# Kernel tuning notes

Measured on AMD Instinct MI355X. Metric: run time of the kernel, lower is better.

The kernel has to match this reference:

```python
"""Hybrid decoder layer: macaron SwiGLU -> parallel head groups (dilated sliding-window attention + mLSTM) -> macaron SwiGLU.

Inputs: x (BATCH, SEQ, D_MODEL) float32 plus per-layer parameters stacked on a leading DEPTH axis.
Output: (BATCH, SEQ, D_MODEL).

Per layer:
  x = x + 1/2 * SwiGLU_1(RMSNorm(x))
  h = RMSNorm(x); P = h @ W_in   (one combined projection, columns partitioned among head groups)
    attention group (8 heads x 64): QK-norm, ALiBi, LongNet mixture of dilated causal windows
        (128,1),(512,4),(2048,16); keys gathered by stride, branches merged by softmax denominators
    mLSTM group (4 heads x 128): causal short conv + SiLU on q/k, exponential input gate,
        sigmoid forget gate, stabilised chunkwise-parallel matrix memory, sigmoid output gate
  per-head RMSNorm of each group output (learned gains), concatenation, W_out; x = x + out
  x = x + 1/2 * SwiGLU_2(RMSNorm(x))
"""
import jax, jax.numpy as jnp
from jax import lax
import numpy as np

D_MODEL = 1024
BATCH = 16
SEQ = 2048
DEPTH = 1

D_MIX = D_MODEL
ATTN_WIDTH = D_MIX // 2
ATTN_HEADS = 8
ATTN_HEAD_DIM = ATTN_WIDTH // ATTN_HEADS
MLSTM_WIDTH = D_MIX - ATTN_WIDTH
MLSTM_HEADS = 4
MLSTM_HEAD_DIM = MLSTM_WIDTH // MLSTM_HEADS
DILATED_CONFIGS = ((128, 1), (512, 4), (2048, 16))
ATTN_BLOCK = 128
MLSTM_CHUNK = 64
CONV_WIDTH = 4
D_FF = ((8 * D_MODEL // 3) + 127) // 128 * 128
NORM_EPS = 1e-6
D_IN = 3 * ATTN_WIDTH + 4 * MLSTM_WIDTH + 2 * MLSTM_HEADS
SPLIT_POINTS = (ATTN_WIDTH, 2 * ATTN_WIDTH, 3 * ATTN_WIDTH,
                3 * ATTN_WIDTH + MLSTM_WIDTH, 3 * ATTN_WIDTH + 2 * MLSTM_WIDTH,
                3 * ATTN_WIDTH + 3 * MLSTM_WIDTH, 3 * ATTN_WIDTH + 4 * MLSTM_WIDTH,
                3 * ATTN_WIDTH + 4 * MLSTM_WIDTH + MLSTM_HEADS)


def rmsnorm(x, w):
    xf = x.astype(jnp.float32)
    y = xf * lax.rsqrt(jnp.mean(xf * xf, axis=-1, keepdims=True) + NORM_EPS)
    return (y * w.astype(jnp.float32)).astype(x.dtype)


def swiglu(x, w_gate, w_up, w_down):
    return (jax.nn.silu(x @ w_gate) * (x @ w_up)) @ w_down


def alibi_slopes(n_heads):
    h = np.arange(1, n_heads + 1, dtype=np.float32)
    return jnp.asarray(2.0 ** (-8.0 * h / n_heads), dtype=jnp.float32)


def split_heads(t, n_heads):
    B, S, _ = t.shape
    return t.reshape(B, S, n_heads, -1).transpose(0, 2, 1, 3)


def merge_heads(t):
    B, H, S, dh = t.shape
    return t.transpose(0, 2, 1, 3).reshape(B, S, H * dh)


def dilated_branch(q, k, v, slopes, window, dilation):
    """Causal dilated window: query t attends to t - j*dilation, j = 0..window/dilation.
    q, k, v: (B, H, S, hd) float32. Returns output (B, H, S, hd) and log-denominator (B, H, S)."""
    B, H, S, hd = q.shape
    blk = ATTN_BLOCK
    n_steps = window // dilation
    assert n_steps <= blk
    L = S // dilation
    nb = -(-L // blk)
    Lp = nb * blk

    def residues(t):
        return t.reshape(B, H, L, dilation, hd).transpose(0, 1, 3, 2, 4)

    qb = jnp.pad(residues(q), ((0, 0), (0, 0), (0, 0), (0, Lp - L), (0, 0)))
    qb = qb.reshape(B, H, dilation, nb, blk, hd)

    def key_blocks(t):
        tp = jnp.pad(residues(t), ((0, 0), (0, 0), (0, 0), (blk, Lp - L), (0, 0)))
        tp = tp.reshape(B, H, dilation, nb + 1, blk, hd)
        return jnp.concatenate([tp[:, :, :, :-1], tp[:, :, :, 1:]], axis=4)

    kb, vb = key_blocks(k), key_blocks(v)
    steps = np.arange(blk)[:, None] + blk - np.arange(2 * blk)[None, :]
    band = (steps >= 0) & (steps <= n_steps)
    exists = (np.arange(nb)[:, None, None] > 0) | (np.arange(2 * blk)[None, None, :] >= blk)
    mask = jnp.asarray(band[None] & exists)
    dist = jnp.asarray((steps * dilation).astype(np.float32))
    s = jnp.einsum('bhrnqd,bhrnkd->bhrnqk', qb, kb)
    s = s - slopes.reshape(H, 1, 1, 1, 1) * dist
    s = jnp.where(mask, s, -jnp.inf)
    m = jnp.max(s, axis=-1, keepdims=True)
    p = jnp.exp(s - m)
    denom = jnp.sum(p, axis=-1, keepdims=True)
    o = jnp.einsum('bhrnqk,bhrnkd->bhrnqd', p, vb) / denom
    lse = (m + jnp.log(denom))[..., 0]
    o = o.reshape(B, H, dilation, Lp, hd)[:, :, :, :L].transpose(0, 1, 3, 2, 4).reshape(B, H, S, hd)
    lse = lse.reshape(B, H, dilation, Lp)[:, :, :, :L].transpose(0, 1, 3, 2).reshape(B, H, S)
    return o, lse


def dilated_attention(q, k, v):
    """LongNet mixture of dilations: branch outputs weighted by their softmax denominators."""
    slopes = alibi_slopes(q.shape[1])
    outs, lses = [], []
    for window, dilation in DILATED_CONFIGS:
        o, lse = dilated_branch(q, k, v, slopes, window, dilation)
        outs.append(o)
        lses.append(lse)
    w = jax.nn.softmax(jnp.stack(lses, axis=0), axis=0)
    return jnp.einsum('gbhs,gbhsd->bhsd', w, jnp.stack(outs, axis=0))


def causal_dwconv(x, w, b):
    K = w.shape[0]
    S = x.shape[1]
    xp = jnp.pad(x, ((0, 0), (K - 1, 0), (0, 0)))
    y = b
    for j in range(K):
        y = y + xp[:, j:j + S] * w[j]
    return y


def mlstm_chunkwise(q, k, v, i_pre, f_pre):
    """Stabilised chunkwise-parallel mLSTM.
    q, k, v: (B, H, S, dh) float32; i_pre, f_pre: (B, H, S) gate pre-activations.
    C_t = f_t C_{t-1} + i_t k_t v_t^T, n_t = f_t n_{t-1} + i_t k_t,
    h_t = q_t C_t / max(|q_t . n_t|, 1), i_t = exp(i_pre), f_t = sigmoid(f_pre)."""
    B, H, S, dh = q.shape
    L = MLSTM_CHUNK
    nc = S // L
    logf = jax.nn.log_sigmoid(f_pre)

    def chunks(t):
        t = t.reshape((B, H, nc, L) + t.shape[3:])
        return jnp.moveaxis(t, 2, 0)

    causal = jnp.asarray(np.tril(np.ones((L, L), dtype=bool)))

    def step(carry, inp):
        C, n, m = carry
        qc, kc, vc, ic, lfc = inp
        b = jnp.cumsum(lfc, axis=-1)
        D = b[..., :, None] - b[..., None, :] + ic[..., None, :]
        D = jnp.where(causal, D, -jnp.inf)
        g = b + m[..., None]
        m_row = jnp.maximum(g, jnp.max(D, axis=-1))
        Dw = jnp.exp(D - m_row[..., None])
        gw = jnp.exp(g - m_row)
        sc = jnp.einsum('bhtd,bhsd->bhts', qc, kc) * Dw
        num = gw[..., None] * jnp.einsum('bhtd,bhde->bhte', qc, C) + jnp.einsum('bhts,bhse->bhte', sc, vc)
        den = gw * jnp.einsum('bhtd,bhd->bht', qc, n) + jnp.sum(sc, axis=-1)
        h = num / jnp.maximum(jnp.abs(den), jnp.exp(-m_row))[..., None]
        bL = b[..., -1]
        a = bL[..., None] - b + ic
        m_new = jnp.maximum(bL + m, jnp.max(a, axis=-1))
        decay = jnp.exp(bL + m - m_new)
        w = jnp.exp(a - m_new[..., None])
        C_new = decay[..., None, None] * C + jnp.einsum('bhs,bhsd,bhse->bhde', w, kc, vc)
        n_new = decay[..., None] * n + jnp.einsum('bhs,bhsd->bhd', w, kc)
        return (C_new, n_new, m_new), h

    init = (jnp.zeros((B, H, dh, dh), jnp.float32), jnp.zeros((B, H, dh), jnp.float32),
            jnp.zeros((B, H), jnp.float32))
    _, hs = lax.scan(step, init, (chunks(q), chunks(k), chunks(v), chunks(i_pre), chunks(logf)))
    return jnp.moveaxis(hs, 0, 2).reshape(B, H, S, dh)


def head_rmsnorm(t, w):
    return t * lax.rsqrt(jnp.mean(t * t, axis=-1, keepdims=True) + NORM_EPS) * w


def hybrid_mixer(h, w_in, q_norm_w, k_norm_w, conv_w, conv_b, i_bias, f_bias,
                 attn_out_gain, mlstm_out_gain, w_out):
    dtype = h.dtype
    proj = (h @ w_in).astype(jnp.float32)
    qa, ka, va, qm, km, vm, om, ig, fg = jnp.split(proj, SPLIT_POINTS, axis=-1)

    scale = ATTN_HEAD_DIM ** -0.5
    qa = head_rmsnorm(split_heads(qa, ATTN_HEADS), q_norm_w.astype(jnp.float32)) * scale
    ka = head_rmsnorm(split_heads(ka, ATTN_HEADS), k_norm_w.astype(jnp.float32))
    va = split_heads(va, ATTN_HEADS)
    attn = dilated_attention(qa, ka, va)
    attn = head_rmsnorm(attn, attn_out_gain.astype(jnp.float32).reshape(ATTN_HEADS, 1, ATTN_HEAD_DIM))

    qk = jax.nn.silu(causal_dwconv(jnp.concatenate([qm, km], axis=-1),
                                   conv_w.astype(jnp.float32), conv_b.astype(jnp.float32)))
    qm, km = jnp.split(qk, 2, axis=-1)
    qm = split_heads(qm, MLSTM_HEADS)
    km = split_heads(km, MLSTM_HEADS) * (MLSTM_HEAD_DIM ** -0.5)
    vm = split_heads(vm, MLSTM_HEADS)
    i_pre = (ig + i_bias.astype(jnp.float32)).transpose(0, 2, 1)
    f_pre = (fg + f_bias.astype(jnp.float32)).transpose(0, 2, 1)
    hm = mlstm_chunkwise(qm, km, vm, i_pre, f_pre)
    hm = jax.nn.sigmoid(split_heads(om, MLSTM_HEADS)) * hm
    hm = head_rmsnorm(hm, mlstm_out_gain.astype(jnp.float32).reshape(MLSTM_HEADS, 1, MLSTM_HEAD_DIM))

    y = jnp.concatenate([merge_heads(attn), merge_heads(hm)], axis=-1).astype(dtype)
    return y @ w_out


def setup_inputs(seed: int = 0) -> dict:
    key = jax.random.key(seed)
    ks = jax.random.split(key, 24)
    f32 = jnp.float32

    def normal(k, shape, scale):
        return jax.random.normal(k, shape, f32) * scale

    def gain(k, shape):
        return 1.0 + 0.05 * jax.random.normal(k, shape, f32)

    f_bias = (jnp.linspace(3.0, 6.0, MLSTM_HEADS, dtype=f32)[None, :]
              + 0.1 * jax.random.normal(ks[12], (DEPTH, MLSTM_HEADS), f32))
    return {
        "x": jax.random.normal(ks[0], (BATCH, SEQ, D_MODEL), f32),
        "ffn1_norm_w": gain(ks[1], (DEPTH, D_MODEL)),
        "ffn1_w_gate": normal(ks[2], (DEPTH, D_MODEL, D_FF), D_MODEL ** -0.5),
        "ffn1_w_up": normal(ks[3], (DEPTH, D_MODEL, D_FF), D_MODEL ** -0.5),
        "ffn1_w_down": normal(ks[4], (DEPTH, D_FF, D_MODEL), D_FF ** -0.5),
        "mix_norm_w": gain(ks[5], (DEPTH, D_MODEL)),
        "w_in": normal(ks[6], (DEPTH, D_MODEL, D_IN), D_MODEL ** -0.5),
        "q_norm_w": gain(ks[7], (DEPTH, ATTN_HEAD_DIM)),
        "k_norm_w": gain(ks[8], (DEPTH, ATTN_HEAD_DIM)),
        "conv_w": normal(ks[9], (DEPTH, CONV_WIDTH, 2 * MLSTM_WIDTH), CONV_WIDTH ** -0.5),
        "conv_b": normal(ks[10], (DEPTH, 2 * MLSTM_WIDTH), 0.02),
        "i_bias": normal(ks[11], (DEPTH, MLSTM_HEADS), 0.1),
        "f_bias": f_bias,
        "attn_out_gain": gain(ks[13], (DEPTH, ATTN_WIDTH)),
        "mlstm_out_gain": gain(ks[14], (DEPTH, MLSTM_WIDTH)),
        "w_out": normal(ks[15], (DEPTH, D_MIX, D_MODEL), D_MIX ** -0.5),
        "ffn2_norm_w": gain(ks[16], (DEPTH, D_MODEL)),
        "ffn2_w_gate": normal(ks[17], (DEPTH, D_MODEL, D_FF), D_MODEL ** -0.5),
        "ffn2_w_up": normal(ks[18], (DEPTH, D_MODEL, D_FF), D_MODEL ** -0.5),
        "ffn2_w_down": normal(ks[19], (DEPTH, D_FF, D_MODEL), D_FF ** -0.5),
    }


def reference(x, ffn1_norm_w, ffn1_w_gate, ffn1_w_up, ffn1_w_down, mix_norm_w, w_in,
              q_norm_w, k_norm_w, conv_w, conv_b, i_bias, f_bias, attn_out_gain,
              mlstm_out_gain, w_out, ffn2_norm_w, ffn2_w_gate, ffn2_w_up, ffn2_w_down):
    for l in range(DEPTH):
        x = x + 0.5 * swiglu(rmsnorm(x, ffn1_norm_w[l]), ffn1_w_gate[l], ffn1_w_up[l], ffn1_w_down[l])
        x = x + hybrid_mixer(rmsnorm(x, mix_norm_w[l]), w_in[l], q_norm_w[l], k_norm_w[l],
                             conv_w[l], conv_b[l], i_bias[l], f_bias[l], attn_out_gain[l],
                             mlstm_out_gain[l], w_out[l])
        x = x + 0.5 * swiglu(rmsnorm(x, ffn2_norm_w[l]), ffn2_w_gate[l], ffn2_w_up[l], ffn2_w_down[l])
    return x
```

## Files before the change

### kernel.hip

```cpp
#include <hip/hip_runtime.h>
#include <hip/hip_cooperative_groups.h>
#include <cstdio>
#include <cstdint>
namespace cg = cooperative_groups;
#ifndef USE_NAIVE_ATTN
#define USE_NAIVE_ATTN 0
#endif
#ifndef USE_NAIVE_MLSTM
#define USE_NAIVE_MLSTM 0
#endif
#ifndef PROBE_DUP
#define PROBE_DUP 0
#endif
#ifndef REP0
#define REP0 1
#endif
#ifndef REP1
#define REP1 1
#endif
#ifndef REP3
#define REP3 1
#endif
#ifndef REP4A
#define REP4A 1
#endif
#ifndef REP4B
#define REP4B 1
#endif
#ifndef REP4C
#define REP4C 1
#endif
namespace pg8 {
#define PG8_LAS __attribute__((address_space(3)))
typedef unsigned short bf16_t;
typedef short bf16x8 __attribute__((ext_vector_type(8)));
typedef float f32x4 __attribute__((ext_vector_type(4)));
typedef unsigned u32x4 __attribute__((ext_vector_type(4)));
constexpr int BM = 256, BK = 64, HALF = 128, HTB = HALF * BK * 2  , STAGE_BYTES = 8 * HTB, NXCD = 8, WGM = 8;

__host__ __device__ __forceinline__ int lds_byte(int r, int c) { const int st = (r >> 4) * 2 + (c >> 5), rr = r & 15, cc = c & 31, ob = rr * 64 + cc * 2; return st * 1024 + (ob ^ (((ob >> 9) & 1) << 5)); }
__host__ __device__ __forceinline__ void stage_rc(int b, int& R, int& C) { const int st = b / 1024, sb = b % 1024, swz = sb ^ (((sb >> 9) & 1) << 5); R = (st >> 1) * 16 + swz / 64; C = (st & 1) * 32 + (swz % 64) / 2; }
__host__ __device__ __forceinline__ int perm32(int rho) { const int n = rho >> 4, i = rho & 15; return 8 * (i >> 2) + 4 * n + (i & 3); }

struct Unit { int pm, pn; };
struct Gemm { const bf16_t* A; const bf16_t* Bt; int M, N, K; };

struct StaticOrder {
    int nM, nN, nwg, G, c;
    __host__ __device__ void init(int M, int N, int G_, int c_) { nM = M / BM; nN = N / BM; nwg = nM * nN; G = G_; c = c_; }
    __host__ __device__ bool next(int i, Unit& u) const {
        const long L = (long)i * G + c; if (L >= nwg) return false;
        int wgid = (int)L; { const int q = nwg / NXCD, r = nwg % NXCD, xcd = wgid % NXCD, off = wgid / NXCD; wgid = (xcd < r ? xcd * (q + 1) : r * (q + 1) + (xcd - r) * q) + off; }
        const int nig = WGM * nN, gid = wgid / nig, fm = gid * WGM, gsz = (nM - fm) < WGM ? (nM - fm) : WGM;
        u.pm = fm + ((wgid % nig) % gsz); u.pn = (wgid % nig) / gsz; return true;
    }
    __device__ __forceinline__ void a_ready(const Unit&) const {}
    __device__ __forceinline__ void done(const Unit&) const {}
};

__device__ __forceinline__ unsigned cvt_pk_bf16(float lo, float hi) { unsigned r; asm volatile("v_cvt_pk_bf16_f32 %0, %1, %2" : "=v"(r) : "v"(lo), "v"(hi)); return r; }
typedef float f32x2 __attribute__((ext_vector_type(2)));
template <class Epi, class Sched, bool ALIGN_EPI = false, bool SP2 = false>
__device__ __forceinline__ void gemm_phase(PG8_LAS unsigned char* lds, const Gemm g, const Sched& S, const Epi& E) {
    int tid = threadIdx.x; asm volatile("" : "+v"(tid));
    const int wid = __builtin_amdgcn_readfirstlane(tid >> 6), lane = tid & 63, wr = wid >> 2, wc = wid & 3, fr = lane & 15, fq = lane >> 4;
    const int K = g.K, nt = K / BK;
    unsigned voffA[2], voffB[2];
#pragma unroll
    for (int i = 0; i < 2; ++i) { int R, C; stage_rc(tid * 16 + i * 8192, R, C); const int Rb = Epi::PERM ? ((R & ~31) + perm32(R & 31)) : R;
        voffA[i] = (unsigned)(R * K + C) * 2u; voffB[i] = (unsigned)(Rb * K + C) * 2u; }
    const size_t kstep = (size_t)(BK * 2);
    const size_t hstep = (size_t)HALF * K * 2;
    const size_t tstep = 2 * hstep;
    const unsigned ldsw = (unsigned)wid * 1024u;
    const int aoff = lds_byte(wr * 64 + fr, fq * 8), boff = lds_byte(wc * 32 + fr, fq * 8);
#define PG8_SA(b, h) (((b) * 2 + (h)) * HTB)
#define PG8_SB(b, h) ((4 + (b) * 2 + (h)) * HTB)
#define PG8_STAGE(bufoff, gbase, voff) do { _Pragma("unroll") for (int _i = 0; _i < 2; ++_i) \
        __builtin_amdgcn_global_load_lds((const unsigned*)((const char*)(gbase) + (voff)[_i]), (PG8_LAS unsigned*)(lds + (bufoff) + ldsw + _i * 8192), 16, 0, 0); } while (0)
#define PG8_LDA(dst, b, h) do { _Pragma("unroll") for (int m = 0; m < 4; ++m) _Pragma("unroll") for (int k = 0; k < 2; ++k) dst[m][k] = *(const PG8_LAS bf16x8*)(lds + PG8_SA(b, h) + aoff + m * 2048 + k * 1024); } while (0)
#define PG8_LDB(dst, b, h) do { _Pragma("unroll") for (int n = 0; n < 2; ++n) _Pragma("unroll") for (int k = 0; k < 2; ++k) dst[n][k] = *(const PG8_LAS bf16x8*)(lds + PG8_SB(b, h) + boff + n * 2048 + k * 1024); } while (0)
#define PG8_MMA(ai, bj, At, Bt) do { __builtin_amdgcn_s_setprio(1); _Pragma("unroll") for (int m = 0; m < 4; ++m) _Pragma("unroll") for (int n = 0; n < 2; ++n) _Pragma("unroll") for (int k = 0; k < 2; ++k) \
        acc[ai][bj][m][n] = __builtin_amdgcn_mfma_f32_16x16x32_bf16(Bt[n][k], At[m][k], acc[ai][bj][m][n], 0, 0, 0); __builtin_amdgcn_s_setprio(0); } while (0)
#define PG8_WAIT_V(n) asm volatile("s_waitcnt vmcnt(" #n ")" ::: "memory")
#define PG8_WAIT_L(n) asm volatile("s_waitcnt lgkmcnt(" #n ")" ::: "memory")
#define PG8_BAR __builtin_amdgcn_s_barrier()
#define PG8_SCHED __builtin_amdgcn_sched_barrier(0)
    Unit cur, nxt; int ui = 0;
    if (!S.next(0, cur)) return;
    f32x4 acc[2][2][4][2];
#pragma unroll
    for (int a = 0; a < 2; ++a)
#pragma unroll
        for (int b = 0; b < 2; ++b)
#pragma unroll
            for (int m = 0; m < 4; ++m)
#pragma unroll
                for (int n = 0; n < 2; ++n) acc[a][b][m][n] = (f32x4){0.f, 0.f, 0.f, 0.f};
    bf16x8 At[4][2], B0[2][2], B1[2][2];
    const char* cA = (const char*)g.A + (size_t)cur.pm * tstep; const char* cB = (const char*)g.Bt + (size_t)cur.pn * tstep;
    S.a_ready(cur);
    if constexpr (SP2) {
        PG8_STAGE(PG8_SB(0, 0), cB, voffB); PG8_STAGE(PG8_SB(0, 1), cB + hstep, voffB); PG8_STAGE(PG8_SA(0, 0), cA, voffA); PG8_STAGE(PG8_SA(0, 1), cA + hstep, voffA);
        if (wr == 1) PG8_BAR;
        PG8_WAIT_V(2); PG8_BAR;
        PG8_STAGE(PG8_SB(1, 0), cB + kstep, voffB); PG8_STAGE(PG8_SA(1, 0), cA + kstep, voffA); PG8_STAGE(PG8_SB(1, 1), cB + hstep + kstep, voffB);
        PG8_WAIT_V(6); PG8_BAR;
    } else {
        PG8_STAGE(PG8_SB(0, 0), cB, voffB); PG8_STAGE(PG8_SA(0, 0), cA, voffA); PG8_STAGE(PG8_SB(0, 1), cB + hstep, voffB); PG8_STAGE(PG8_SA(0, 1), cA + hstep, voffA);
        if (wr == 1) PG8_BAR;
        PG8_WAIT_V(4); PG8_BAR;
        PG8_STAGE(PG8_SB(1, 0), cB + kstep, voffB); PG8_STAGE(PG8_SA(1, 0), cA + kstep, voffA); PG8_STAGE(PG8_SB(1, 1), cB + hstep + kstep, voffB);
        PG8_WAIT_V(6); PG8_BAR;
    }
    for (;;) {
        const bool has_next = S.next(ui + 1, nxt);
        const char* nA = has_next ? (const char*)g.A + (size_t)nxt.pm * tstep : cA; const char* nB = has_next ? (const char*)g.Bt + (size_t)nxt.pn * tstep : cB;
        for (int t = 0; t < nt; t += 2) {
            const bool last = (t == nt - 2);
            const char* a1 = cA + (size_t)(t + 1) * kstep;
            const char* a2 = last ? nA : cA + (size_t)(t + 2) * kstep; const char* b2 = last ? nB : cB + (size_t)(t + 2) * kstep;
            const char* a3 = a2 + kstep; const char* b3 = b2 + kstep;
            if (last && has_next) S.a_ready(nxt);
            if constexpr (SP2) {
            PG8_LDB(B0, 0, 0); PG8_LDB(B1, 0, 1); PG8_SCHED; PG8_LDA(At, 0, 0); PG8_STAGE(PG8_SA(1, 1), a1 + hstep, voffA);
            PG8_WAIT_V(8); PG8_WAIT_L(0); PG8_BAR; PG8_MMA(0, 0, At, B0); PG8_MMA(0, 1, At, B1); PG8_BAR; PG8_SCHED;
            PG8_LDA(At, 0, 1); PG8_STAGE(PG8_SB(0, 0), b2, voffB); PG8_STAGE(PG8_SB(0, 1), b2 + hstep, voffB); PG8_STAGE(PG8_SA(0, 0), a2, voffA);
            PG8_WAIT_V(8); PG8_WAIT_L(0); PG8_BAR; PG8_MMA(1, 0, At, B0); PG8_MMA(1, 1, At, B1); PG8_BAR; PG8_SCHED;
            PG8_LDB(B0, 1, 0); PG8_LDB(B1, 1, 1); PG8_SCHED; PG8_LDA(At, 1, 0); PG8_STAGE(PG8_SA(0, 1), a2 + hstep, voffA);
            PG8_WAIT_V(8); PG8_WAIT_L(0); PG8_BAR; PG8_MMA(0, 0, At, B0); PG8_MMA(0, 1, At, B1); PG8_BAR; PG8_SCHED;
            PG8_LDA(At, 1, 1); PG8_STAGE(PG8_SB(1, 0), b3, voffB); PG8_STAGE(PG8_SB(1, 1), b3 + hstep, voffB); PG8_STAGE(PG8_SA(1, 0), a3, voffA);
            PG8_WAIT_V(8); PG8_WAIT_L(0); PG8_BAR; PG8_MMA(1, 0, At, B0); PG8_MMA(1, 1, At, B1); PG8_BAR; PG8_SCHED;
            } else {
            PG8_LDB(B0, 0, 0); PG8_SCHED; PG8_LDA(At, 0, 0); PG8_STAGE(PG8_SA(1, 1), a1 + hstep, voffA);
            PG8_WAIT_L(8); PG8_BAR; PG8_WAIT_L(0); PG8_MMA(0, 0, At, B0); PG8_BAR; PG8_SCHED;
            PG8_LDB(B1, 0, 1); PG8_STAGE(PG8_SB(0, 0), b2, voffB);
            PG8_BAR; PG8_WAIT_L(0); PG8_MMA(0, 1, At, B1); PG8_BAR;
            PG8_LDA(At, 0, 1); PG8_STAGE(PG8_SA(0, 0), a2, voffA);
            PG8_BAR; PG8_WAIT_L(0); PG8_MMA(1, 0, At, B0); PG8_BAR; PG8_SCHED;
            PG8_STAGE(PG8_SB(0, 1), b2 + hstep, voffB);
            PG8_WAIT_V(6); PG8_BAR; PG8_MMA(1, 1, At, B1); PG8_BAR;
            PG8_LDB(B0, 1, 0); PG8_SCHED; PG8_LDA(At, 1, 0); PG8_STAGE(PG8_SA(0, 1), a2 + hstep, voffA);
            PG8_WAIT_L(8); PG8_BAR; PG8_WAIT_L(0); PG8_MMA(0, 0, At, B0); PG8_BAR; PG8_SCHED;
            PG8_LDB(B1, 1, 1); PG8_STAGE(PG8_SB(1, 0), b3, voffB);
            PG8_BAR; PG8_WAIT_L(0); PG8_MMA(0, 1, At, B1); PG8_BAR;
            PG8_LDA(At, 1, 1); PG8_STAGE(PG8_SA(1, 0), a3, voffA);
            PG8_BAR; PG8_WAIT_L(0); PG8_MMA(1, 0, At, B0); PG8_BAR; PG8_SCHED;
            PG8_STAGE(PG8_SB(1, 1), b3 + hstep, voffB);
            PG8_WAIT_V(6); PG8_BAR; PG8_MMA(1, 1, At, B1); PG8_BAR;
            }
        }
        if constexpr (ALIGN_EPI) { if (wr == 0) PG8_BAR; }
        if constexpr (!Epi::AFTER_DRAIN) { E(acc, cur, wr, wc, fr, fq); S.done(cur); }
        if (!has_next) break;
#pragma unroll
        for (int a = 0; a < 2; ++a)
#pragma unroll
            for (int b = 0; b < 2; ++b)
#pragma unroll
                for (int m = 0; m < 4; ++m)
#pragma unroll
                    for (int n = 0; n < 2; ++n) acc[a][b][m][n] = (f32x4){0.f, 0.f, 0.f, 0.f};
        cur = nxt; cA = nA; cB = nB; ++ui;
        if constexpr (ALIGN_EPI) { if (wr == 1) PG8_BAR; }
    }
    PG8_WAIT_V(0);
    if constexpr (!ALIGN_EPI) { if (wr == 0) PG8_BAR; }
    PG8_BAR;
    if constexpr (Epi::AFTER_DRAIN) { E.fused(acc, cur, wr, wc, fr, fq, lds, wid, lane); S.done(cur); }
#undef PG8_SA
#undef PG8_SB
#undef PG8_STAGE
#undef PG8_LDA
#undef PG8_LDB
#undef PG8_MMA
#undef PG8_WAIT_V
#undef PG8_WAIT_L
#undef PG8_BAR
#undef PG8_SCHED
}
}

#define LAS __attribute__((address_space(3)))
typedef pg8::bf16_t bf16_t;
typedef pg8::f32x4 f32x4;
typedef pg8::u32x4 u32x4;
typedef pg8::bf16x8 bf16x8;
typedef unsigned u32x2 __attribute__((ext_vector_type(2)));
constexpr int MTOK = 32768, SEQL = 2048, DM = 1024, DFF = 2816, NGU = 2 * DFF, DINP = 3840, DIN = 3592, PW = 3584;
constexpr float EPS = 1e-6f, LOG2E = 1.4426950408889634f;
constexpr size_t MiB = 1u << 20;
// ... 79 lines not shown
        for (int ai = 0; ai < 2; ++ai)
#pragma unroll
            for (int m = 0; m < 4; ++m) {
                const int row = row0 + ai * 128 + m * 16; float ss = 0.f;
#pragma unroll
                for (int bj = 0; bj < 2; ++bj) {
                    const size_t off = (size_t)row * DM + col0 + bj * 128;
                    float o[8];
                    if (BASE_BF16) { const u32x4 bw = *(const u32x4*)((const bf16_t*)base + off);
#pragma unroll
                        for (int e = 0; e < 4; ++e) { o[2 * e] = __uint_as_float(bw[e] << 16); o[2 * e + 1] = __uint_as_float(bw[e] & 0xffff0000u); } }
                    else { const f32x4 b0 = *(const f32x4*)((const float*)base + off), b1 = *(const f32x4*)((const float*)base + off + 4);
#pragma unroll
                        for (int e = 0; e < 4; ++e) { o[e] = b0[e]; o[4 + e] = b1[e]; } }
#pragma unroll
                    for (int n = 0; n < 2; ++n)
#pragma unroll
                        for (int e = 0; e < 4; ++e) { const float v = o[4 * n + e] + alpha * acc[ai][bj][m][n][e]; o[4 * n + e] = v; ss += v * v; }
                    if (OUT_BF16) { u32x4 w; w.x = pk2(o[0], o[1]); w.y = pk2(o[2], o[3]); w.z = pk2(o[4], o[5]); w.w = pk2(o[6], o[7]); *(u32x4*)((bf16_t*)out + off) = w; }
                    else { *(f32x4*)((float*)out + off) = (f32x4){o[0], o[1], o[2], o[3]}; *(f32x4*)((float*)out + off + 4) = (f32x4){o[4], o[5], o[6], o[7]}; }
                }
                if (sumsq) { ss += __shfl_xor(ss, 16); ss += __shfl_xor(ss, 32); if (fq == 0) atomicAdd(sumsq + row, ss); }
            }
    }
};
struct EpiProj {
    static constexpr bool PERM = true, AFTER_DRAIN = false;
    bf16_t* P; float* G; const float* sumsq; const float* qw; const float* kw; const float* ib; const float* fb;
    __device__ __forceinline__ void operator()(const f32x4 (&acc)[2][2][4][2], const pg8::Unit& u, int wr, int wc, int fr, int fq) const {
        const int row0 = u.pm * 256 + wr * 64 + fr;
        if (u.pn < 4) {
            const float* w = (u.pn < 2) ? qw : kw; const float sc = (u.pn < 2) ? 0.125f * LOG2E : 1.f;
            f32x4 wv[2][2];
#pragma unroll
            for (int bj = 0; bj < 2; ++bj)
#pragma unroll
                for (int n = 0; n < 2; ++n) wv[bj][n] = *(const f32x4*)(w + 32 * bj + 8 * fq + 4 * n);
#pragma unroll
            for (int ai = 0; ai < 2; ++ai)
#pragma unroll
                for (int m = 0; m < 4; ++m) {
                    const int row = row0 + ai * 128 + m * 16;
                    const float rs = rsqrtf(sumsq[row] * (1.f / 1024.f) + EPS);
                    f32x4 v[2][2]; float ss = 0.f;
#pragma unroll
                    for (int bj = 0; bj < 2; ++bj)
#pragma unroll
                        for (int n = 0; n < 2; ++n) { v[bj][n] = acc[ai][bj][m][n] * rs; ss += (v[bj][n][0] * v[bj][n][0] + v[bj][n][1] * v[bj][n][1]) + (v[bj][n][2] * v[bj][n][2] + v[bj][n][3] * v[bj][n][3]); }
                    ss += __shfl_xor(ss, 16); ss += __shfl_xor(ss, 32);
                    const float r = rsqrtf(ss * (1.f / 64.f) + EPS) * sc;
#pragma unroll
                    for (int bj = 0; bj < 2; ++bj) {
                        const f32x4 a = v[bj][0] * wv[bj][0] * r, b = v[bj][1] * wv[bj][1] * r;
                        u32x4 o; o.x = pk2(a[0], a[1]); o.y = pk2(a[2], a[3]); o.z = pk2(b[0], b[1]); o.w = pk2(b[2], b[3]);
                        *(u32x4*)(P + (size_t)row * PW + u.pn * 256 + 64 * wc + 32 * bj + 8 * fq) = o;
                    }
                }
        } else if (u.pn < 14) {
#pragma unroll
            for (int ai = 0; ai < 2; ++ai)
#pragma unroll
                for (int m = 0; m < 4; ++m) {
                    const int row = row0 + ai * 128 + m * 16;
                    const float rs = rsqrtf(sumsq[row] * (1.f / 1024.f) + EPS);
#pragma unroll
                    for (int bj = 0; bj < 2; ++bj) {
                        const f32x4 a = acc[ai][bj][m][0] * rs, b = acc[ai][bj][m][1] * rs;
                        u32x4 o; o.x = pk2(a[0], a[1]); o.y = pk2(a[2], a[3]); o.z = pk2(b[0], b[1]); o.w = pk2(b[2], b[3]);
                        *(u32x4*)(P + (size_t)row * PW + u.pn * 256 + 128 * bj + 32 * wc + 8 * fq) = o;
                    }
                }
        } else {
            if (wc == 0 && fq == 0) {
                const f32x4 bi = *(const f32x4*)ib, bf = *(const f32x4*)fb;
#pragma unroll
                for (int ai = 0; ai < 2; ++ai)
#pragma unroll
                    for (int m = 0; m < 4; ++m) {
                        const int row = row0 + ai * 128 + m * 16;
                        const float rs = rsqrtf(sumsq[row] * (1.f / 1024.f) + EPS);
                        *(f32x4*)(G + (size_t)row * 8) = acc[ai][0][m][0] * rs + bi;
                        *(f32x4*)(G + (size_t)row * 8 + 4) = acc[ai][0][m][1] * rs + bf;
                    }
            }
        }
    }
};

__device__ __forceinline__ void gates_job(const bf16_t* XN, const bf16_t* WIN, const float* sumsq, const float* ib, const float* fb, float* G, LAS unsigned char* lds) {
    const int tid = tid_here(), lane = tid & 63, wave = tid >> 6, fr = lane & 15, fq = lane >> 4;
#pragma unroll
    for (int i = 0; i < 4; ++i) { const int pc = tid + 512 * i, rw = pc >> 7, ch = pc & 127;
        *(LAS u32x4*)(lds + rw * 2064 + 16 * ch) = *(const u32x4*)(WIN + (size_t)(3584 + rw) * 1024 + 8 * ch); }
    __syncthreads();
    for (int rb = blockIdx.x * 8 + wave; rb < MTOK / 16; rb += gridDim.x * 8) {
        const int row0 = rb * 16;
        const bf16_t* ap = XN + (size_t)(row0 + fr) * 1024 + 8 * fq;
        const LAS unsigned char* bp = lds + fr * 2064 + 16 * fq;
        bf16x8 af[32];
#pragma unroll
        for (int ks = 0; ks < 32; ++ks) af[ks] = *(const bf16x8*)(ap + 32 * ks);
        f32x4 acc = {0.f, 0.f, 0.f, 0.f};
#pragma unroll
        for (int ks = 0; ks < 32; ++ks) acc = __builtin_amdgcn_mfma_f32_16x16x32_bf16(af[ks], *(const LAS bf16x8*)(bp + 64 * ks), acc, 0, 0, 0);
        if (fr < 8) { const float bias = (fr < 4) ? ib[fr] : fb[fr - 4];
#pragma unroll
            for (int e = 0; e < 4; ++e) { const int row = row0 + 4 * fq + e; G[(size_t)row * 8 + fr] = acc[e] * rsqrtf(sumsq[row] * (1.f / 1024.f) + EPS) + bias; } }
    }
    __syncthreads();
}
__device__ __forceinline__ int dest_row0(int n0, int mode) {
    if (mode == 1) return 256 * (n0 / 128) + (n0 % 128);
    if (mode == 2) return 256 * (n0 / 128) + 128 + (n0 % 128);
    if (mode == 3 && n0 < 1024) { const int tile = n0 / 256, within = n0 % 256, wc = within / 64, bj = (within % 64) / 32; return 256 * tile + 128 * bj + 32 * wc; }
    return n0;
}
__device__ __forceinline__ void transpose_item(const float* W, int ldw, int nblk, int K, bf16_t* WT, int mode, LAS float* scr, int item, int lane, const float* kscale = nullptr) {
    const int kb = item / nblk, nb = item % nblk, k0 = 64 * kb, n0 = 32 * nb, d0 = dest_row0(n0, mode);
#pragma unroll 8
    for (int i = 0; i < 32; ++i) { const int kk = 2 * i + (lane >> 5); scr[kk * 33 + (lane & 31)] = W[(size_t)(k0 + kk) * ldw + n0 + (lane & 31)] * (kscale ? kscale[k0 + kk] : 1.f); }
    asm volatile("s_waitcnt lgkmcnt(0)" ::: "memory");
    const int c = lane & 7;
#pragma unroll
    for (int j = 0; j < 4; ++j) { const int n = (lane >> 3) + 8 * j; const LAS float* s = scr + (8 * c) * 33 + n;
        u32x4 o; o.x = pk2(s[0 * 33], s[1 * 33]); o.y = pk2(s[2 * 33], s[3 * 33]); o.z = pk2(s[4 * 33], s[5 * 33]); o.w = pk2(s[6 * 33], s[7 * 33]);
        *(u32x4*)(WT + (size_t)(d0 + n) * K + k0 + 8 * c) = o; }
    asm volatile("s_waitcnt lgkmcnt(0)" ::: "memory");
}
__device__ __forceinline__ void rms_row_to_bf16(const float* xrow, const float* w, bf16_t* orow, int lane) {
    const f32x4* xr = (const f32x4*)xrow + lane; const f32x4* wr_ = (const f32x4*)w + lane;
    f32x4 v[4]; float s = 0.f;
#pragma unroll
    for (int j = 0; j < 4; ++j) { v[j] = xr[64 * j]; s += (v[j][0] * v[j][0] + v[j][1] * v[j][1]) + (v[j][2] * v[j][2] + v[j][3] * v[j][3]); }
    const float rstd = rsqrtf(wave_sum(s) * (1.f / 1024.f) + EPS);
    u32x2* o8 = (u32x2*)orow + lane;
#pragma unroll
    for (int j = 0; j < 4; ++j) { const f32x4 g = wr_[64 * j]; u32x2 o; o.x = pk2(v[j][0] * rstd * g[0], v[j][1] * rstd * g[1]); o.y = pk2(v[j][2] * rstd * g[2], v[j][3] * rstd * g[3]); o8[64 * j] = o; }
}

struct Args { const float* in[20]; float* out; unsigned char* ws; };
enum { I_X = 0, I_N1, I_G1, I_U1, I_D1, I_NM, I_WIN, I_QNW, I_KNW, I_CW, I_CB, I_IB, I_FB, I_AG, I_MG, I_WO, I_N2, I_G2, I_U2, I_D2 };

__device__ __forceinline__ void prologue(const Args& a, LAS unsigned char* lds) {
    const int tid = tid_here(), lane = tid & 63, wave = tid >> 6, G = gridDim.x;
    const int gw = blockIdx.x * 8 + wave, NGW = G * 8; const int gt = blockIdx.x * 512 + tid, NGT = G * 512;
    unsigned char* ws = a.ws;
    for (int i = gt; i < 2 * MTOK; i += NGT) ((float*)(ws + WS_SS2))[i] = 0.f;
    { bf16_t* WIN = (bf16_t*)(ws + WS_WIN); const float* W = a.in[I_WIN];
      for (int i = gt; i < 8 * 1024; i += NGT) { const int j = i >> 10, k = i & 1023; WIN[(size_t)(3584 + j) * 1024 + k] = f2bf1(W[(size_t)k * DIN + 3584 + j] * a.in[I_NM][k]); }
      for (int i = gt; i < 248 * 1024 / 8; i += NGT) ((u32x4*)(WIN + (size_t)3592 * 1024))[i] = (u32x4){0u, 0u, 0u, 0u}; }
    LAS float* scr = (LAS float*)(lds + wave * 16384);
    constexpr int I_GU = 16 * 88, I_DN = 44 * 32, I_IN = 16 * 112, I_OUT = 16 * 32;
    constexpr int NITEMS = 4 * I_GU + 2 * I_DN + I_IN + I_OUT;
    const f32x4* wr_ = (const f32x4*)a.in[I_N1] + lane; f32x4 g[4];
#pragma unroll
    for (int j = 0; j < 4; ++j) g[j] = wr_[64 * j];
    for (int trip = 0; ; ++trip) {
        const int it = gw + trip * NGW, m = gw + 2 * trip * NGW, m2 = m + NGW;
        const bool has_it = it < NITEMS, has1 = m < MTOK, has2 = m2 < MTOK;
        if (!has_it && !has1) break;
        f32x4 va[4], vb[4];
        if (has1) { const f32x4* xa = (const f32x4*)(a.in[I_X] + (size_t)m * DM) + lane; const f32x4* xb = (const f32x4*)(a.in[I_X] + (size_t)(has2 ? m2 : m) * DM) + lane;
#pragma unroll
            for (int j = 0; j < 4; ++j) { va[j] = xa[64 * j]; vb[j] = xb[64 * j]; } }
        if (has_it) {
            int r = it;
            if (r < I_GU) transpose_item(a.in[I_G1], DFF, 88, 1024, (bf16_t*)(ws + WS_WG1), 1, scr, r, lane);
            else if ((r -= I_GU) < I_GU) transpose_item(a.in[I_U1], DFF, 88, 1024, (bf16_t*)(ws + WS_WG1), 2, scr, r, lane);
            else if ((r -= I_GU) < I_GU) transpose_item(a.in[I_G2], DFF, 88, 1024, (bf16_t*)(ws + WS_WG2), 1, scr, r, lane, a.in[I_N2]);
            else if ((r -= I_GU) < I_GU) transpose_item(a.in[I_U2], DFF, 88, 1024, (bf16_t*)(ws + WS_WG2), 2, scr, r, lane, a.in[I_N2]);
            else if ((r -= I_GU) < I_DN) transpose_item(a.in[I_D1], DM, 32, DFF, (bf16_t*)(ws + WS_WD1), 0, scr, r, lane);
            else if ((r -= I_DN) < I_DN) transpose_item(a.in[I_D2], DM, 32, DFF, (bf16_t*)(ws + WS_WD2), 0, scr, r, lane);
            else if ((r -= I_DN) < I_IN) transpose_item(a.in[I_WIN], DIN, 112, 1024, (bf16_t*)(ws + WS_WIN), 3, scr, r, lane, a.in[I_NM]);
            else { r -= I_IN; transpose_item(a.in[I_WO], DM, 32, 1024, (bf16_t*)(ws + WS_WOUT), 0, scr, r, lane); }
        }
        if (has1) {
            float sa = 0.f, sb = 0.f;
#pragma unroll
            for (int j = 0; j < 4; ++j) { sa += (va[j][0] * va[j][0] + va[j][1] * va[j][1]) + (va[j][2] * va[j][2] + va[j][3] * va[j][3]); sb += (vb[j][0] * vb[j][0] + vb[j][1] * vb[j][1]) + (vb[j][2] * vb[j][2] + vb[j][3] * vb[j][3]); }
            const float ra = rsqrtf(wave_sum(sa) * (1.f / 1024.f) + EPS), rb = rsqrtf(wave_sum(sb) * (1.f / 1024.f) + EPS);
            u32x2* oa = (u32x2*)((bf16_t*)(ws + WS_XN) + (size_t)m * DM) + lane; u32x2* ob = (u32x2*)((bf16_t*)(ws + WS_XN) + (size_t)m2 * DM) + lane;
#pragma unroll
            for (int j = 0; j < 4; ++j) { u32x2 o; o.x = pk2(va[j][0] * ra * g[j][0], va[j][1] * ra * g[j][1]); o.y = pk2(va[j][2] * ra * g[j][2], va[j][3] * ra * g[j][3]); oa[64 * j] = o; }
            if (has2) {
#pragma unroll
                for (int j = 0; j < 4; ++j) { u32x2 o; o.x = pk2(vb[j][0] * rb * g[j][0], vb[j][1] * rb * g[j][1]); o.y = pk2(vb[j][2] * rb * g[j][2], vb[j][3] * rb * g[j][3]); ob[64 * j] = o; } }
        }
    }
}

__device__ __forceinline__ void attn_naive(const bf16_t* P, const float* gain, bf16_t* Y) {
    for (int idx = blockIdx.x * 512 + threadIdx.x; idx < 8 * MTOK; idx += gridDim.x * 512) {
        const int h = idx >> 15, row = idx & (MTOK - 1), t = row & (SEQL - 1);
        float q[64], o[64]; float l = 0.f;
        { const bf16_t* qp = P + (size_t)row * PW + PC_QA + h * 64;
#pragma unroll
          for (int c = 0; c < 8; ++c) { const u32x4 w = *(const u32x4*)(qp + 8 * c);
#pragma unroll
            for (int e = 0; e < 4; ++e) { q[8 * c + 2 * e] = __uint_as_float(w[e] << 16); q[8 * c + 2 * e + 1] = __uint_as_float(w[e] & 0xffff0000u); } } }
#pragma unroll
        for (int d = 0; d < 64; ++d) o[d] = 0.f;
        const float slope = exp2f(-(float)(h + 1)) * LOG2E;
        for (int g = 0; g < 3; ++g) {
            const int dil = (g == 0) ? 1 : (g == 1) ? 4 : 16;
            for (int j = 0; j <= 128; ++j) {
                const int dist = j * dil; if (dist > t) break;
                const bf16_t* kp = P + (size_t)(row - dist) * PW + PC_KA + h * 64; const bf16_t* vp = kp + (PC_VA - PC_KA);
                float s = 0.f;
#pragma unroll
                for (int c = 0; c < 8; ++c) { const u32x4 w = *(const u32x4*)(kp + 8 * c);
#pragma unroll
                    for (int e = 0; e < 4; ++e) { s += q[8 * c + 2 * e] * __uint_as_float(w[e] << 16); s += q[8 * c + 2 * e + 1] * __uint_as_float(w[e] & 0xffff0000u); } }
                const float p = exp2f(s - slope * (float)dist); l += p;
#pragma unroll
                for (int c = 0; c < 8; ++c) { const u32x4 w = *(const u32x4*)(vp + 8 * c);
#pragma unroll
                    for (int e = 0; e < 4; ++e) { o[8 * c + 2 * e] += p * __uint_as_float(w[e] << 16); o[8 * c + 2 * e + 1] += p * __uint_as_float(w[e] & 0xffff0000u); } }
            }
        }
        const float inv = 1.f / l; float ss = 0.f;
#pragma unroll
        for (int d = 0; d < 64; ++d) { o[d] *= inv; ss += o[d] * o[d]; }
        const float r = rsqrtf(ss * (1.f / 64.f) + EPS);
        bf16_t* yp = Y + (size_t)row * DM + h * 64; const float* gp = gain + h * 64;
#pragma unroll
        for (int c = 0; c < 8; ++c) { u32x4 w;
#pragma unroll
            for (int e = 0; e < 4; ++e) w[e] = pk2(o[8 * c + 2 * e] * r * gp[8 * c + 2 * e], o[8 * c + 2 * e + 1] * r * gp[8 * c + 2 * e + 1]);
            *(u32x4*)(yp + 8 * c) = w; }
    }
}
__device__ __forceinline__ void mlstm_naive(const bf16_t* P, const float* Gt, const float* cw, const float* cb, const float* gain, bf16_t* Y, LAS float* sm) {
    LAS float* qs = sm; LAS float* ks = sm + 128; LAS float* part = sm + 256; LAS float* red = sm + 768;
    const int tid = threadIdx.x, lane = tid & 63, e = tid & 127, g = tid >> 7;
    for (int st = blockIdx.x; st < 64; st += gridDim.x) {
        const int b = st >> 2, h = st & 3;
        float C[32]; float nn = 0.f;
#pragma unroll
        for (int d = 0; d < 32; ++d) C[d] = 0.f;
        for (int t = 0; t < SEQL; ++t) {
            const int row = b * SEQL + t;
            if (tid < 256) {
                const int which = tid >> 7, ch = h * 128 + (tid & 127), c = which * 512 + ch;
                float acc = cb[c];
#pragma unroll
                for (int j = 0; j < 4; ++j) { const int tt = t - 3 + j; if (tt >= 0) acc += cw[j * 1024 + c] * bf2f(P[(size_t)(row - 3 + j) * PW + PC_QM + which * 512 + ch]); }
                float val = silu_f(acc); if (which) val *= 0.08838834764831845f;
                (which ? ks : qs)[tid & 127] = val;
            }
            __syncthreads();
            const float ig = __expf(Gt[(size_t)row * 8 + h]), fg = sigmoid_f(Gt[(size_t)row * 8 + 4 + h]);
            const float ve = bf2f(P[(size_t)row * PW + PC_VM + h * 128 + e]);
            float pn = 0.f;
#pragma unroll
            for (int d = 0; d < 32; ++d) { const int dk = g * 32 + d; C[d] = fg * C[d] + ig * ks[dk] * ve; pn += qs[dk] * C[d]; }
            part[g * 128 + e] = pn;
            if (tid < 128) { nn = fg * nn + ig * ks[tid]; const float qn = wave_sum(qs[tid] * nn); if (lane == 0) red[tid >> 6] = qn; }
            __syncthreads();
            float hval = 0.f;
            if (tid < 128) {
                const float num = (part[e] + part[128 + e]) + (part[256 + e] + part[384 + e]);
                const float den = red[0] + red[1];
                hval = num / fmaxf(fabsf(den), 1.f);
                hval *= sigmoid_f(bf2f(P[(size_t)row * PW + PC_OM + h * 128 + e]));
                const float ss = wave_sum(hval * hval); if (lane == 0) red[2 + (tid >> 6)] = ss;
            }
            __syncthreads();
            if (tid < 128) { const float r = rsqrtf((red[2] + red[3]) * (1.f / 128.f) + EPS); Y[(size_t)row * DM + 512 + h * 128 + e] = f2bf1(hval * r * gain[h * 128 + e]); }
        }
    }
}
#define XB_TMO      128
#define XB_XCNT(j)  (256  + 64 * (j))
#define XB_XSUB(j)  (1280 + 64 * (j))
#define XB_XGEN(j)  (2304 + 64 * (j))
#define XB_TOP      3328
#define XB_TOPGEN   3392
#define XCD_BAR_WORDS 3456
#define XB_SPIN_CAP (1u << 18)

__device__ __forceinline__ unsigned xb_ld(unsigned* p)              { return __hip_atomic_load(p, __ATOMIC_RELAXED, __HIP_MEMORY_SCOPE_AGENT); }
__device__ __forceinline__ unsigned xb_add(unsigned* p, unsigned v) { return __hip_atomic_fetch_add(p, v, __ATOMIC_RELAXED, __HIP_MEMORY_SCOPE_AGENT); }
__device__ __forceinline__ unsigned xb_xcc_id() { return (unsigned)__builtin_amdgcn_s_getreg((3 << 11) | 20) & 0xFu; }
#define XB_SPIN(cond, bar) do { unsigned _sp = 0; while (cond) { __builtin_amdgcn_s_sleep(1); \
    if ((++_sp & 255u) == 0u) { if (xb_ld(&(bar)[XB_TMO])) break; if (_sp > XB_SPIN_CAP) { atomicAdd(&(bar)[XB_TMO], 1u); break; } } } } while (0)

struct XcdBarrier {
    unsigned* bar; unsigned x;
    volatile LAS unsigned* st;
};

__device__ __forceinline__ XcdBarrier xcd_barrier_post(unsigned* bar, volatile LAS unsigned* st) {
    XcdBarrier b; b.bar = bar; b.x = xb_xcc_id(); b.st = st;
    if (threadIdx.x == 0) (void)xb_add(&bar[XB_XCNT(b.x)], 1u);
    return b;
}
__device__ __forceinline__ void xcd_barrier_complete(unsigned* bar, unsigned x, unsigned& nloc, unsigned& nx) {
    const unsigned G = gridDim.x * gridDim.y * gridDim.z;
    unsigned sum, cnt, mine, sp = 0u;
    for (;;) {
        sum = 0u; cnt = 0u; mine = 0u;
#pragma unroll
        for (unsigned j = 0; j < 16; ++j) { const unsigned c = xb_ld(&bar[XB_XCNT(j)]); sum += c; cnt += (c > 0u) ? 1u : 0u; mine = (j == x) ? c : mine; }
        if (sum == G) break;
        __builtin_amdgcn_s_sleep(1);
        if ((++sp & 255u) == 0u) { if (xb_ld(&bar[XB_TMO])) break; if (sp > XB_SPIN_CAP) { atomicAdd(&bar[XB_TMO], 1u); break; } }
    }
    nloc = mine > 0u ? mine : 1u; nx = cnt > 0u ? cnt : 1u;
}

__device__ __forceinline__ void xcd_barrier(const XcdBarrier& b) {
    asm volatile("s_waitcnt vmcnt(0)" ::: "memory");
    __syncthreads();
    if (threadIdx.x == 0) {
        unsigned* bar = b.bar;
        __builtin_amdgcn_s_waitcnt(0);
        unsigned nloc = b.st[0], nx = b.st[1];
        if (nloc == 0u) { xcd_barrier_complete(bar, b.x, nloc, nx); b.st[0] = nloc; b.st[1] = nx; }
        const unsigned old = xb_add(&bar[XB_XSUB(b.x)], 1u);
        const unsigned gen = old / nloc;
        if (old + 1u == (gen + 1u) * nloc) {
            __builtin_amdgcn_fence(__ATOMIC_RELEASE, "agent");
            asm volatile("s_waitcnt vmcnt(0)" ::: "memory");
            const unsigned og = xb_add(&bar[XB_TOP], 1u);
            const unsigned tg = og / nx;
            if (og + 1u == (tg + 1u) * nx) xb_add(&bar[XB_TOPGEN], 1u);
            else XB_SPIN(xb_ld(&bar[XB_TOPGEN]) == tg, bar);
            __builtin_amdgcn_fence(__ATOMIC_ACQUIRE, "agent");
            xb_add(&bar[XB_XGEN(b.x)], 1u);
            asm volatile("s_waitcnt vmcnt(0)" ::: "memory");
// ... 535 lines not shown
```

Baseline: 1.663 ms.

## Split prologue weight transposes from RMSNorm loop and narrow GEMM group width

```diff
diff --git a/kernel.hip b/kernel.hip
--- a/kernel.hip
+++ b/kernel.hip
@@ -36,7 +36,7 @@
 typedef short bf16x8 __attribute__((ext_vector_type(8)));
 typedef float f32x4 __attribute__((ext_vector_type(4)));
 typedef unsigned u32x4 __attribute__((ext_vector_type(4)));
-constexpr int BM = 256, BK = 64, HALF = 128, HTB = HALF * BK * 2  , STAGE_BYTES = 8 * HTB, NXCD = 8, WGM = 8;
+constexpr int BM = 256, BK = 64, HALF = 128, HTB = HALF * BK * 2  , STAGE_BYTES = 8 * HTB, NXCD = 8, WGM = 2;
 
 __host__ __device__ __forceinline__ int lds_byte(int r, int c) { const int st = (r >> 4) * 2 + (c >> 5), rr = r & 15, cc = c & 31, ob = rr * 64 + cc * 2; return st * 1024 + (ob ^ (((ob >> 9) & 1) << 5)); }
 __host__ __device__ __forceinline__ void stage_rc(int b, int& R, int& C) { const int st = b / 1024, sb = b % 1024, swz = sb ^ (((sb >> 9) & 1) << 5); R = (st >> 1) * 16 + swz / 64; C = (st & 1) * 32 + (swz % 64) / 2; }
@@ -422,30 +422,27 @@
     LAS float* scr = (LAS float*)(lds + wave * 16384);
     constexpr int I_GU = 16 * 88, I_DN = 44 * 32, I_IN = 16 * 112, I_OUT = 16 * 32;
     constexpr int NITEMS = 4 * I_GU + 2 * I_DN + I_IN + I_OUT;
-    const f32x4* wr_ = (const f32x4*)a.in[I_N1] + lane; f32x4 g[4];
-#pragma unroll
-    for (int j = 0; j < 4; ++j) g[j] = wr_[64 * j];
-    for (int trip = 0; ; ++trip) {
-        const int it = gw + trip * NGW, m = gw + 2 * trip * NGW, m2 = m + NGW;
-        const bool has_it = it < NITEMS, has1 = m < MTOK, has2 = m2 < MTOK;
-        if (!has_it && !has1) break;
-        f32x4 va[4], vb[4];
-        if (has1) { const f32x4* xa = (const f32x4*)(a.in[I_X] + (size_t)m * DM) + lane; const f32x4* xb = (const f32x4*)(a.in[I_X] + (size_t)(has2 ? m2 : m) * DM) + lane;
-#pragma unroll
-            for (int j = 0; j < 4; ++j) { va[j] = xa[64 * j]; vb[j] = xb[64 * j]; } }
-        if (has_it) {
-            int r = it;
-            if (r < I_GU) transpose_item(a.in[I_G1], DFF, 88, 1024, (bf16_t*)(ws + WS_WG1), 1, scr, r, lane);
-            else if ((r -= I_GU) < I_GU) transpose_item(a.in[I_U1], DFF, 88, 1024, (bf16_t*)(ws + WS_WG1), 2, scr, r, lane);
-            else if ((r -= I_GU) < I_GU) transpose_item(a.in[I_G2], DFF, 88, 1024, (bf16_t*)(ws + WS_WG2), 1, scr, r, lane, a.in[I_N2]);
-            else if ((r -= I_GU) < I_GU) transpose_item(a.in[I_U2], DFF, 88, 1024, (bf16_t*)(ws + WS_WG2), 2, scr, r, lane, a.in[I_N2]);
-            else if ((r -= I_GU) < I_DN) transpose_item(a.in[I_D1], DM, 32, DFF, (bf16_t*)(ws + WS_WD1), 0, scr, r, lane);
-            else if ((r -= I_DN) < I_DN) transpose_item(a.in[I_D2], DM, 32, DFF, (bf16_t*)(ws + WS_WD2), 0, scr, r, lane);
-            else if ((r -= I_DN) < I_IN) transpose_item(a.in[I_WIN], DIN, 112, 1024, (bf16_t*)(ws + WS_WIN), 3, scr, r, lane, a.in[I_NM]);
-            else { r -= I_IN; transpose_item(a.in[I_WO], DM, 32, 1024, (bf16_t*)(ws + WS_WOUT), 0, scr, r, lane); }
-        }
-        if (has1) {
-            float sa = 0.f, sb = 0.f;
+    for (int it = gw; it < NITEMS; it += NGW) {
+        int r = it;
+        if (r < I_GU) { transpose_item(a.in[I_G1], DFF, 88, 1024, (bf16_t*)(ws + WS_WG1), 1, scr, r, lane); continue; } r -= I_GU;
+        if (r < I_GU) { transpose_item(a.in[I_U1], DFF, 88, 1024, (bf16_t*)(ws + WS_WG1), 2, scr, r, lane); continue; } r -= I_GU;
+        if (r < I_GU) { transpose_item(a.in[I_G2], DFF, 88, 1024, (bf16_t*)(ws + WS_WG2), 1, scr, r, lane, a.in[I_N2]); continue; } r -= I_GU;
+        if (r < I_GU) { transpose_item(a.in[I_U2], DFF, 88, 1024, (bf16_t*)(ws + WS_WG2), 2, scr, r, lane, a.in[I_N2]); continue; } r -= I_GU;
+        if (r < I_DN) { transpose_item(a.in[I_D1], DM, 32, DFF, (bf16_t*)(ws + WS_WD1), 0, scr, r, lane); continue; } r -= I_DN;
+        if (r < I_DN) { transpose_item(a.in[I_D2], DM, 32, DFF, (bf16_t*)(ws + WS_WD2), 0, scr, r, lane); continue; } r -= I_DN;
+        if (r < I_IN) { transpose_item(a.in[I_WIN], DIN, 112, 1024, (bf16_t*)(ws + WS_WIN), 3, scr, r, lane, a.in[I_NM]); continue; } r -= I_IN;
+        transpose_item(a.in[I_WO], DM, 32, 1024, (bf16_t*)(ws + WS_WOUT), 0, scr, r, lane);
+    }
+    {
+        const f32x4* wr_ = (const f32x4*)a.in[I_N1] + lane; f32x4 g[4];
+#pragma unroll
+        for (int j = 0; j < 4; ++j) g[j] = wr_[64 * j];
+        for (int m = gw; m < MTOK; m += 2 * NGW) {
+            const int m2 = m + NGW; const bool has2 = m2 < MTOK;
+            const f32x4* xa = (const f32x4*)(a.in[I_X] + (size_t)m * DM) + lane; const f32x4* xb = (const f32x4*)(a.in[I_X] + (size_t)(has2 ? m2 : m) * DM) + lane;
+            f32x4 va[4], vb[4]; float sa = 0.f, sb = 0.f;
+#pragma unroll
+            for (int j = 0; j < 4; ++j) { va[j] = xa[64 * j]; vb[j] = xb[64 * j]; }
 #pragma unroll
             for (int j = 0; j < 4; ++j) { sa += (va[j][0] * va[j][0] + va[j][1] * va[j][1]) + (va[j][2] * va[j][2] + va[j][3] * va[j][3]); sb += (vb[j][0] * vb[j][0] + vb[j][1] * vb[j][1]) + (vb[j][2] * vb[j][2] + vb[j][3] * vb[j][3]); }
             const float ra = rsqrtf(wave_sum(sa) * (1.f / 1024.f) + EPS), rb = rsqrtf(wave_sum(sb) * (1.f / 1024.f) + EPS);
```

Result: no change. 1.645 ms (-1.1%).
